# Kernel tuning notes

Hardware: AMD Instinct MI355X
Metric: run time of the kernel (lower is better)

The kernel has to match this reference:

```python
"""Hybrid YOCO-style decoder trunk: differential-attention self-decoder layer(s) followed by
stick-breaking cross-decoder layer(s) that all read one shared K/V computed from the
residual stream after the last differential layer. Sandwich RMSNorm around every sub-layer,
dense SwiGLU channel mixer in every layer, partial rotary (first quarter of each head dim,
theta=500000) on the differential attention only; stick-breaking uses no positional encoding.

Inputs: x (BATCH, SEQ, D_MODEL) float32 plus per-layer weights (see setup_inputs).
Output: (BATCH, SEQ, D_MODEL).
"""
import math
import jax, jax.numpy as jnp
from jax import lax

D_MODEL = 1024
BATCH = 4
SEQ = 4096
DEPTH = 2

N_A_LAYERS = max(1, DEPTH // 2)
N_B_LAYERS = DEPTH - N_A_LAYERS

A_HEADS = D_MODEL // 128
A_HEAD_DIM = 64
A_V_DIM = 2 * A_HEAD_DIM
A_QK_WIDTH = A_HEADS * 2 * A_HEAD_DIM
A_V_WIDTH = A_HEADS * A_V_DIM
LAMBDA_INIT_BASE = 0.8
LAMBDA_INIT_AMP = 0.6
LAMBDA_INIT_RATE = 0.3

ROPE_THETA = 500000.0
ROT_DIM = A_HEAD_DIM // 4

B_HEADS = D_MODEL // 64
B_HEAD_DIM = 64
B_WIDTH = B_HEADS * B_HEAD_DIM

D_FF = -(-8 * D_MODEL // (3 * 256)) * 256

Q_BLOCK = 128
EPS = 1e-6


def rms_norm(x, g):
    x32 = x.astype(jnp.float32)
    y = x32 * lax.rsqrt(jnp.mean(x32 * x32, axis=-1, keepdims=True) + EPS)
    return (y * g.astype(jnp.float32)).astype(x.dtype)


def rope_tables(seq):
    pos = jnp.arange(seq, dtype=jnp.float32)
    inv_freq = ROPE_THETA ** (-jnp.arange(0, ROT_DIM, 2, dtype=jnp.float32) / ROT_DIM)
    ang = pos[:, None] * inv_freq[None, :]
    return jnp.cos(ang), jnp.sin(ang)


def apply_partial_rope(t, cos, sin):
    half = ROT_DIM // 2
    t1 = t[..., :half].astype(jnp.float32)
    t2 = t[..., half:ROT_DIM].astype(jnp.float32)
    r1 = t1 * cos - t2 * sin
    r2 = t2 * cos + t1 * sin
    return jnp.concatenate([r1.astype(t.dtype), r2.astype(t.dtype), t[..., ROT_DIM:]], axis=-1)


def to_blocks(t):
    b, h, s, d = t.shape
    return t.reshape(b, h, s // Q_BLOCK, Q_BLOCK, d).transpose(2, 0, 1, 3, 4)


def from_blocks(o):
    nb, b, h, qb, d = o.shape
    return o.transpose(1, 0, 3, 2, 4).reshape(b, nb * qb, h, d)


def diff_attention(h, w_qkv, w_o, lq1, lk1, lq2, lk2, subln_g, lambda_init, cos, sin):
    b, s, _ = h.shape
    qkv = h @ w_qkv
    q, k, v = jnp.split(qkv, [A_QK_WIDTH, 2 * A_QK_WIDTH], axis=-1)
    q = q.reshape(b, s, 2 * A_HEADS, A_HEAD_DIM).transpose(0, 2, 1, 3)
    k = k.reshape(b, s, 2 * A_HEADS, A_HEAD_DIM).transpose(0, 2, 1, 3)
    v = v.reshape(b, s, A_HEADS, A_V_DIM).transpose(0, 2, 1, 3)
    q = apply_partial_rope(q, cos, sin)
    k = apply_partial_rope(k, cos, sin)
    f32 = jnp.float32
    lam = (jnp.exp(jnp.sum(lq1.astype(f32) * lk1.astype(f32)))
           - jnp.exp(jnp.sum(lq2.astype(f32) * lk2.astype(f32))) + lambda_init)
    scale = A_HEAD_DIM ** -0.5
    kpos = jnp.arange(s)
    n_blocks = s // Q_BLOCK

    def block(args):
        qb, start = args
        sc = jnp.einsum('bhqd,bhkd->bhqk', qb, k).astype(f32) * scale
        qpos = start + jnp.arange(Q_BLOCK)
        mask = kpos[None, :] <= qpos[:, None]
        p = jax.nn.softmax(jnp.where(mask, sc, -jnp.inf), axis=-1)
        p = p.reshape(b, A_HEADS, 2, Q_BLOCK, s)
        a = p[:, :, 0] - lam * p[:, :, 1]
        return jnp.einsum('bhqk,bhkd->bhqd', a.astype(v.dtype), v)

    o = lax.map(block, (to_blocks(q), jnp.arange(n_blocks) * Q_BLOCK))
    o = from_blocks(o)
    o = rms_norm(o, subln_g) * (1.0 - lambda_init)
    return o.reshape(b, s, A_V_WIDTH).astype(h.dtype) @ w_o


def stick_breaking_attention(h, w_q, w_o, k, v):
    b, s, _ = h.shape
    q = (h @ w_q).reshape(b, s, B_HEADS, B_HEAD_DIM).transpose(0, 2, 1, 3)
    f32 = jnp.float32
    scale = B_HEAD_DIM ** -0.5
    kpos = jnp.arange(s)
    n_blocks = s // Q_BLOCK

    def block(args):
        qb, start = args
        z = jnp.einsum('bhqd,bhkd->bhqk', qb, k).astype(f32) * scale
        qpos = start + jnp.arange(Q_BLOCK)
        mask = kpos[None, :] < qpos[:, None]
        log_beta = jax.nn.log_sigmoid(z)
        log_1m = jnp.where(mask, jax.nn.log_sigmoid(-z), 0.0)
        between = lax.cumsum(log_1m, axis=3, reverse=True) - log_1m
        a = jnp.where(mask, jnp.exp(log_beta + between), 0.0)
        return jnp.einsum('bhqk,bhkd->bhqd', a.astype(v.dtype), v)

    o = lax.map(block, (to_blocks(q), jnp.arange(n_blocks) * Q_BLOCK))
    o = from_blocks(o).reshape(b, s, B_WIDTH)
    return o @ w_o


def swiglu(h, w_gate_up, w_down):
    gate, up = jnp.split(h @ w_gate_up, 2, axis=-1)
    return (jax.nn.silu(gate) * up) @ w_down


def setup_inputs(seed: int = 0) -> dict:
    key = jax.random.key(seed)
    ks = jax.random.split(key, 24)
    f32 = jnp.float32

    def w(k, shape, fan_in):
        return jax.random.normal(k, shape, f32) * (fan_in ** -0.5)

    def gain(k, shape):
        return 1.0 + 0.02 * jax.random.normal(k, shape, f32)

    return {
        'x': jax.random.normal(ks[0], (BATCH, SEQ, D_MODEL), f32),
        'a_w_qkv': w(ks[1], (N_A_LAYERS, D_MODEL, 2 * A_QK_WIDTH + A_V_WIDTH), D_MODEL),
        'a_w_o': w(ks[2], (N_A_LAYERS, A_V_WIDTH, D_MODEL), A_V_WIDTH),
        'a_lambda_q1': 0.1 * jax.random.normal(ks[3], (N_A_LAYERS, A_HEAD_DIM), f32),
        'a_lambda_k1': 0.1 * jax.random.normal(ks[4], (N_A_LAYERS, A_HEAD_DIM), f32),
        'a_lambda_q2': 0.1 * jax.random.normal(ks[5], (N_A_LAYERS, A_HEAD_DIM), f32),
        'a_lambda_k2': 0.1 * jax.random.normal(ks[6], (N_A_LAYERS, A_HEAD_DIM), f32),
        'a_subln_g': gain(ks[7], (N_A_LAYERS, A_V_DIM)),
        'kv_norm_g': gain(ks[8], (D_MODEL,)),
        'kv_w': w(ks[9], (D_MODEL, 2 * B_WIDTH), D_MODEL),
        'b_w_q': w(ks[10], (N_B_LAYERS, D_MODEL, B_WIDTH), D_MODEL),
        'b_w_o': w(ks[11], (N_B_LAYERS, B_WIDTH, D_MODEL), B_WIDTH),
        'mix_pre_g': gain(ks[12], (DEPTH, D_MODEL)),
        'mix_post_g': gain(ks[13], (DEPTH, D_MODEL)),
        'ffn_pre_g': gain(ks[14], (DEPTH, D_MODEL)),
        'ffn_post_g': gain(ks[15], (DEPTH, D_MODEL)),
        'ffn_w_gate_up': w(ks[16], (DEPTH, D_MODEL, 2 * D_FF), D_MODEL),
        'ffn_w_down': w(ks[17], (DEPTH, D_FF, D_MODEL), D_FF),
    }


def reference(x, a_w_qkv, a_w_o, a_lambda_q1, a_lambda_k1, a_lambda_q2, a_lambda_k2,
              a_subln_g, kv_norm_g, kv_w, b_w_q, b_w_o, mix_pre_g, mix_post_g,
              ffn_pre_g, ffn_post_g, ffn_w_gate_up, ffn_w_down):
    b, s, _ = x.shape
    cos, sin = rope_tables(s)
    shared_k = None
    shared_v = None
    for layer in range(DEPTH):
        h = rms_norm(x, mix_pre_g[layer])
        if layer < N_A_LAYERS:
            lambda_init = LAMBDA_INIT_BASE - LAMBDA_INIT_AMP * math.exp(-LAMBDA_INIT_RATE * layer)
            m = diff_attention(h, a_w_qkv[layer], a_w_o[layer],
                               a_lambda_q1[layer], a_lambda_k1[layer],
                               a_lambda_q2[layer], a_lambda_k2[layer],
                               a_subln_g[layer], lambda_init, cos, sin)
        else:
            if shared_k is None:
                kv = rms_norm(x, kv_norm_g) @ kv_w
                kk, vv = jnp.split(kv, 2, axis=-1)
                shared_k = kk.reshape(b, s, B_HEADS, B_HEAD_DIM).transpose(0, 2, 1, 3)
                shared_v = vv.reshape(b, s, B_HEADS, B_HEAD_DIM).transpose(0, 2, 1, 3)
            j = layer - N_A_LAYERS
            m = stick_breaking_attention(h, b_w_q[j], b_w_o[j], shared_k, shared_v)
        x = x + rms_norm(m, mix_post_g[layer])
        f = swiglu(rms_norm(x, ffn_pre_g[layer]), ffn_w_gate_up[layer], ffn_w_down[layer])
        x = x + rms_norm(f, ffn_post_g[layer])
    return x
```

## Files before the change

### kernel.hip

```cpp
#include <hip/hip_runtime.h>
#include <hip/hip_cooperative_groups.h>
#include <cstdio>
#include <cstdint>
#include <cmath>
namespace cg = cooperative_groups;
namespace pg8 {
#define PG8_LAS __attribute__((address_space(3)))
typedef unsigned short bf16_t;
typedef short bf16x8 __attribute__((ext_vector_type(8)));
typedef float f32x4 __attribute__((ext_vector_type(4)));
typedef unsigned u32x4 __attribute__((ext_vector_type(4)));
constexpr int BM = 256, BK = 64, HALF = 128, HTB = HALF * BK * 2  , STAGE_BYTES = 8 * HTB, NXCD = 8, WGM = 8;

__host__ __device__ __forceinline__ int lds_byte(int r, int c) { const int st = (r >> 4) * 2 + (c >> 5), rr = r & 15, cc = c & 31, ob = rr * 64 + cc * 2; return st * 1024 + (ob ^ (((ob >> 9) & 1) << 5)); }
__host__ __device__ __forceinline__ void stage_rc(int b, int& R, int& C) { const int st = b / 1024, sb = b % 1024, swz = sb ^ (((sb >> 9) & 1) << 5); R = (st >> 1) * 16 + swz / 64; C = (st & 1) * 32 + (swz % 64) / 2; }
__host__ __device__ __forceinline__ int perm32(int rho) { const int n = rho >> 4, i = rho & 15; return 8 * (i >> 2) + 4 * n + (i & 3); }

struct Unit { int pm, pn; };
struct Gemm { const bf16_t* A; const bf16_t* Bt; int M, N, K, lda, ldb; };

struct StaticOrder {
    int nM, nN, nwg, G, c;
    __host__ __device__ void init(int M, int N, int G_, int c_) { nM = M / BM; nN = N / BM; nwg = nM * nN; G = G_; c = c_; }
    __host__ __device__ bool next(int i, Unit& u) const {
// ... 134 lines not shown
            PG8_WAIT_V(8); PG8_WAIT_L(0); PG8_BAR; PG8_MMA(1, 0, At, B0); PG8_MMA(1, 1, At, B1); PG8_BAR; PG8_SCHED;
            } else {
            PG8_LDB(B0, 0, 0); PG8_SCHED; PG8_LDA(At, 0, 0); PG8_STAGE(PG8_SA(1, 1), a1 + hstepA, voffA);
            PG8_WAIT_L(8); PG8_BAR; PG8_WAIT_L(0); PG8_MMA(0, 0, At, B0); PG8_BAR; PG8_SCHED;
            PG8_LDB(B1, 0, 1); PG8_STAGE(PG8_SB(0, 0), b2, voffB);
            PG8_BAR; PG8_WAIT_L(0); PG8_MMA(0, 1, At, B1); PG8_BAR;
            PG8_LDA(At, 0, 1); PG8_STAGE(PG8_SA(0, 0), a2, voffA);
            PG8_BAR; PG8_WAIT_L(0); PG8_MMA(1, 0, At, B0); PG8_BAR; PG8_SCHED;
            PG8_STAGE(PG8_SB(0, 1), b2 + hstepB, voffB);
            PG8_WAIT_V(6); PG8_BAR; PG8_MMA(1, 1, At, B1); PG8_BAR;
            PG8_LDB(B0, 1, 0); PG8_SCHED; PG8_LDA(At, 1, 0); PG8_STAGE(PG8_SA(0, 1), a2 + hstepA, voffA);
            PG8_WAIT_L(8); PG8_BAR; PG8_WAIT_L(0); PG8_MMA(0, 0, At, B0); PG8_BAR; PG8_SCHED;
            PG8_LDB(B1, 1, 1); PG8_STAGE(PG8_SB(1, 0), b3, voffB);
            PG8_BAR; PG8_WAIT_L(0); PG8_MMA(0, 1, At, B1); PG8_BAR;
            PG8_LDA(At, 1, 1); PG8_STAGE(PG8_SA(1, 0), a3, voffA);
            PG8_BAR; PG8_WAIT_L(0); PG8_MMA(1, 0, At, B0); PG8_BAR; PG8_SCHED;
            PG8_STAGE(PG8_SB(1, 1), b3 + hstepB, voffB);
            PG8_WAIT_V(6); PG8_BAR; PG8_MMA(1, 1, At, B1); PG8_BAR;
            }
        }
        if constexpr (ALIGN_EPI) { if (wr == 0) PG8_BAR; }
        if constexpr (!Epi::AFTER_DRAIN) { E(acc, cur, wr, wc, fr, fq); S.done(cur); }
        if (!has_next) break;
#pragma unroll
        for (int a = 0; a < 2; ++a)
#pragma unroll
            for (int b = 0; b < 2; ++b)
#pragma unroll
                for (int m = 0; m < 4; ++m)
#pragma unroll
                    for (int n = 0; n < 2; ++n) acc[a][b][m][n] = (f32x4){0.f, 0.f, 0.f, 0.f};
        cur = nxt; cA = nA; cB = nB; ++ui;
        if constexpr (ALIGN_EPI) { if (wr == 1) PG8_BAR; }
    }
    PG8_WAIT_V(0);
    if constexpr (!ALIGN_EPI) { if (wr == 0) PG8_BAR; }
    PG8_BAR;
    if constexpr (Epi::AFTER_DRAIN) { E.fused(acc, cur, wr, wc, fr, fq, lds, wid, lane); S.done(cur); }
#undef PG8_SA
#undef PG8_SB
#undef PG8_STAGE
#undef PG8_LDA
#undef PG8_LDB
#undef PG8_MMA
#undef PG8_WAIT_V
#undef PG8_WAIT_L
#undef PG8_BAR
#undef PG8_SCHED
}
}

namespace att {
#define ALAS __attribute__((address_space(3)))
typedef short bf16x8 __attribute__((ext_vector_type(8)));
typedef float f32x16 __attribute__((ext_vector_type(16)));
typedef float f32x4 __attribute__((ext_vector_type(4)));
typedef unsigned u32x4 __attribute__((ext_vector_type(4)));
typedef unsigned short bf16_t;
constexpr int SEQ = 4096, LDQ = 2048, LDV = 16384;
constexpr int KP = 144, VP = 144, KBUF = 64 * KP, VBUF = 128 * VP;
constexpr int OFF_K = 0, OFF_V = 2 * KBUF, OFF_WSF = OFF_V + 2 * VBUF, OFF_OST = OFF_WSF + 8 * 256, LDS_BYTES = OFF_OST + 8 * 8192;
__device__ __forceinline__ unsigned cvtpk(float lo, float hi) { unsigned r; asm("v_cvt_pk_bf16_f32 %0, %1, %2" : "=v"(r) : "v"(lo), "v"(hi)); return r; }
__device__ __forceinline__ float swap_max(float m) { auto rr = __builtin_amdgcn_permlane32_swap(__float_as_uint(m), __float_as_uint(m), false, false); return fmaxf(__uint_as_float(rr[0]), __uint_as_float(rr[1])); }
__device__ __forceinline__ float swap_sum(float m) { auto rr = __builtin_amdgcn_permlane32_swap(__float_as_uint(m), __float_as_uint(m), false, false); return __uint_as_float(rr[0]) + __uint_as_float(rr[1]); }
__device__ __forceinline__ float swap_other(float m, int hi) { auto rr = __builtin_amdgcn_permlane32_swap(__float_as_uint(m), __float_as_uint(m), false, false); return __uint_as_float(hi ? rr[0] : rr[1]); }
#define MFMA32(a, b, c) __builtin_amdgcn_mfma_f32_32x32x16_bf16((a), (b), (c), 0, 0, 0)


__device__ __forceinline__ void diff_unit(ALAS unsigned char* lds, const bf16_t* QK, const bf16_t* VT, bf16_t* O, int b, int hp, int u, float lam, const float* subg, float outscale) {
    int tid_ = threadIdx.x; asm volatile("" : "+v"(tid_));
    const int tid = tid_, lane = tid & 63, r32 = lane & 31, hi = lane >> 5, w = __builtin_amdgcn_readfirstlane(tid >> 6);
    const int q0 = 256 * u, NT = 4 * u + 4, qrel = 32 * w + r32;
    const size_t rowbase = (size_t)b * SEQ;
    ALAS float* wsf = (ALAS float*)(lds + OFF_WSF) + w * 64;
    const int srow = tid >> 3, sch = tid & 7;
    const int kperm = (r32 & ~12) | ((r32 & 4) << 1) | ((r32 & 8) >> 1);
    const unsigned kst = (unsigned)(srow * KP + sch * 16), vst = (unsigned)(srow * VP + sch * 16);
    unsigned svp[4][8];
#pragma unroll 1
    for (int hh = 0; hh < 2; ++hh) {
        const int hq = 2 * hp + hh;
        const bf16_t* Qw = QK + (rowbase + q0 + 32 * w + r32) * LDQ + hq * 64 + hi * 8;
        bf16x8 qr[4];
#pragma unroll
        for (int d0 = 0; d0 < 4; ++d0) qr[d0] = *(const bf16x8*)(Qw + d0 * 16);
        const bf16_t* Kg = QK + (rowbase + srow) * LDQ + 1024 + hq * 64 + sch * 8;
        const bf16_t* Vg = VT + (size_t)(hp * 128 + srow) * LDV + rowbase + sch * 8;
        u32x4 kr = *(const u32x4*)Kg, v0 = *(const u32x4*)Vg, v1 = *(const u32x4*)(Vg + (size_t)64 * LDV);
        *(ALAS u32x4*)(lds + OFF_K + kst) = kr; *(ALAS u32x4*)(lds + OFF_V + vst) = v0; *(ALAS u32x4*)(lds + OFF_V + 64 * VP + vst) = v1;
        __syncthreads();
        float mhat = 0.f, l = 0.f; f32x16 o[4]; f32x16 zero16;
#pragma unroll
        for (int i = 0; i < 4; ++i)
#pragma unroll
            for (int r = 0; r < 16; ++r) o[i][r] = 0.f;
#pragma unroll
        for (int r = 0; r < 16; ++r) zero16[r] = 0.f;
#pragma unroll 1
        for (int t = 0; t < NT; ++t) {
            const int buf = t & 1; const bool more = (t + 1 < NT);
            if (more) { kr = *(const u32x4*)(Kg + (size_t)(t + 1) * 64 * LDQ); v0 = *(const u32x4*)(Vg + (t + 1) * 64); v1 = *(const u32x4*)(Vg + (size_t)64 * LDV + (t + 1) * 64); }
            const int jb = t - (NT - 4);
            if (!(jb >= 0 && 64 * jb > 32 * w + 31)) {
                const ALAS unsigned char* Kl = lds + OFF_K + buf * KBUF + kperm * KP + hi * 16;
                f32x16 p0, p1;
#pragma unroll
                for (int d0 = 0; d0 < 4; ++d0) { const bf16x8 a0 = *(const ALAS bf16x8*)(Kl + d0 * 32), a1 = *(const ALAS bf16x8*)(Kl + 32 * KP + d0 * 32);
                    if (d0 == 0) { p0 = MFMA32(a0, qr[0], zero16); p1 = MFMA32(a1, qr[0], zero16); } else { p0 = MFMA32(a0, qr[d0], p0); p1 = MFMA32(a1, qr[d0], p1); } }
                if (jb >= 0) { const int kb0 = 64 * jb + 8 * hi;
#pragma unroll
                    for (int r = 0; r < 16; ++r) { const int key = kb0 + 16 * (r >> 3) + (r & 7); if (key > qrel) p0[r] = -INFINITY; if (key + 32 > qrel) p1[r] = -INFINITY; } }
                float rm = fmaxf(p0[0], p1[0]);
#pragma unroll
                for (int r = 1; r < 16; ++r) rm = fmaxf(rm, fmaxf(p0[r], p1[r]));
                rm = swap_max(rm);
                if (t == 0) { mhat = rm; }
                else if (__any(rm - mhat > 8.f)) {
                    const float dl = fmaxf(rm - mhat, 0.f); mhat += dl;
                    const float f = __builtin_amdgcn_exp2f(-dl); l *= f; if (hi == 0) wsf[r32] = f;
#pragma unroll
                    for (int g = 0; g < 4; ++g) { const f32x4 f4 = *(const ALAS f32x4*)(wsf + 8 * g + 4 * hi);
#pragma unroll
                        for (int i = 0; i < 4; ++i)
#pragma unroll
                            for (int e = 0; e < 4; ++e) o[i][4 * g + e] *= f4[e]; }
                }
                float ls = 0.f;
#pragma unroll
                for (int r = 0; r < 16; ++r) { p0[r] = __builtin_amdgcn_exp2f(p0[r] - mhat); p1[r] = __builtin_amdgcn_exp2f(p1[r] - mhat); ls += p0[r] + p1[r]; }
                l += ls;
                bf16x8 pa[4];
#pragma unroll
                for (int uu = 0; uu < 2; ++uu) { u32x4 a, c; a.x = cvtpk(p0[8 * uu], p0[8 * uu + 1]); a.y = cvtpk(p0[8 * uu + 2], p0[8 * uu + 3]); a.z = cvtpk(p0[8 * uu + 4], p0[8 * uu + 5]); a.w = cvtpk(p0[8 * uu + 6], p0[8 * uu + 7]);
                    c.x = cvtpk(p1[8 * uu], p1[8 * uu + 1]); c.y = cvtpk(p1[8 * uu + 2], p1[8 * uu + 3]); c.z = cvtpk(p1[8 * uu + 4], p1[8 * uu + 5]); c.w = cvtpk(p1[8 * uu + 6], p1[8 * uu + 7]);
                    pa[uu] = __builtin_bit_cast(bf16x8, a); pa[2 + uu] = __builtin_bit_cast(bf16x8, c); }
                const ALAS unsigned char* Vl = lds + OFF_V + buf * VBUF + r32 * VP + hi * 16;
                bf16x8 vb[2][4];
#pragma unroll
                for (int g = 0; g < 4; ++g) vb[0][g] = *(const ALAS bf16x8*)(Vl + g * 32);
                __builtin_amdgcn_sched_barrier(0);
#pragma unroll
                for (int i = 0; i < 4; ++i) {
                    if (i < 3) {
#pragma unroll
                        for (int g = 0; g < 4; ++g) vb[(i + 1) & 1][g] = *(const ALAS bf16x8*)(Vl + (i + 1) * 32 * VP + g * 32); }
#pragma unroll
                    for (int g = 0; g < 4; ++g) o[i] = MFMA32(pa[g], vb[i & 1][g], o[i]);
                    __builtin_amdgcn_sched_barrier(0);
                }
            }
            if (more) { const int nb = buf ^ 1; *(ALAS u32x4*)(lds + OFF_K + nb * KBUF + kst) = kr; *(ALAS u32x4*)(lds + OFF_V + nb * VBUF + vst) = v0; *(ALAS u32x4*)(lds + OFF_V + nb * VBUF + 64 * VP + vst) = v1; }
            __syncthreads();
        }
        l = swap_sum(l);
        if (hi == 0) wsf[r32] = 1.f / l;
#pragma unroll
        for (int g = 0; g < 4; ++g) { const f32x4 f4 = *(const ALAS f32x4*)(wsf + 8 * g + 4 * hi);
#pragma unroll
            for (int i = 0; i < 4; ++i)
#pragma unroll
                for (int e = 0; e < 4; ++e) o[i][4 * g + e] *= f4[e]; }
        if (hh == 0) {
#pragma unroll
            for (int i = 0; i < 4; ++i)
#pragma unroll
                for (int j = 0; j < 8; ++j) svp[i][j] = cvtpk(o[i][2 * j], o[i][2 * j + 1]);
        } else {
            float gg[4];
#pragma unroll
            for (int i = 0; i < 4; ++i) gg[i] = subg[32 * i + r32] * outscale;
            ALAS bf16_t* stg = (ALAS bf16_t*)(lds + OFF_OST) + w * 4096;
#pragma unroll
            for (int r = 0; r < 16; ++r) {
                float c[4], part = 0.f;
#pragma unroll
                for (int i = 0; i < 4; ++i) { const float s0 = __uint_as_float((r & 1) ? (svp[i][r >> 1] & 0xffff0000u) : (svp[i][r >> 1] << 16)); c[i] = s0 - lam * o[i][r]; part += c[i] * c[i]; }
                part += __shfl_xor(part, 1); part += __shfl_xor(part, 2); part += __shfl_xor(part, 4); part += __shfl_xor(part, 8); part += __shfl_xor(part, 16);
                const float rstd = __builtin_amdgcn_rsqf(part * (1.f / 128.f) + 1e-6f);
                const int row = (r & 3) + 8 * (r >> 2) + 4 * hi;
#pragma unroll
                for (int i = 0; i < 4; ++i) stg[row * 128 + 32 * i + r32] = (bf16_t)(cvtpk(c[i] * rstd * gg[i], 0.f) & 0xffffu);
            }
            const ALAS bf16_t* sp = stg + (lane >> 4) * 128 + (lane & 15) * 8;
            bf16_t* gp = O + (rowbase + q0 + 32 * w + (lane >> 4)) * LDQ + hp * 128 + (lane & 15) * 8;
#pragma unroll 1
            for (int it = 0; it < 8; ++it) { const u32x4 v = *(const ALAS u32x4*)sp; *(u32x4*)gp = v; sp += 4 * 128; gp += 4 * LDQ; }
        }
    }
}

__device__ __forceinline__ void sb_unit(ALAS unsigned char* lds, const bf16_t* QK, const bf16_t* VT, bf16_t* O, int b, int h, int u) {
    int tid_ = threadIdx.x; asm volatile("" : "+v"(tid_));
    const int tid = tid_, lane = tid & 63, r32 = lane & 31, hi = lane >> 5, w = __builtin_amdgcn_readfirstlane(tid >> 6);
    const int q0 = 256 * u, NT = 4 * u + 4, qrel = 32 * w + r32;
    const size_t rowbase = (size_t)b * SEQ;
    const int srow = tid >> 3, sch = tid & 7;
    const int kperm = (r32 & ~12) | ((r32 & 4) << 1) | ((r32 & 8) >> 1);
    const unsigned kst = (unsigned)(srow * KP + sch * 16), vst = (unsigned)(srow * VP + sch * 16);
    const bf16_t* Qw = QK + (rowbase + q0 + 32 * w + r32) * LDQ + h * 64 + hi * 8;
    bf16x8 qr[4];
#pragma unroll
    for (int d0 = 0; d0 < 4; ++d0) qr[d0] = *(const bf16x8*)(Qw + d0 * 16);
    const bf16_t* Kg = QK + (rowbase + srow) * LDQ + 1024 + h * 64 + sch * 8;
    const bf16_t* Vg = VT + (size_t)(h * 64 + srow) * LDV + rowbase + sch * 8;
    u32x4 kr = *(const u32x4*)(Kg + (size_t)(NT - 1) * 64 * LDQ), v0 = *(const u32x4*)(Vg + (NT - 1) * 64);
    *(ALAS u32x4*)(lds + OFF_K + kst) = kr; *(ALAS u32x4*)(lds + OFF_V + vst) = v0;
    __syncthreads();
    float R = 0.f; f32x16 o[2];
#pragma unroll
    for (int i = 0; i < 2; ++i)
#pragma unroll
        for (int r = 0; r < 16; ++r) o[i][r] = 0.f;
    bool wdone = false;
#pragma unroll 1
    for (int t = NT - 1, it = 0; ; --t, ++it) {
        const int buf = it & 1; const bool more = (t > 0);
        if (more) { kr = *(const u32x4*)(Kg + (size_t)(t - 1) * 64 * LDQ); v0 = *(const u32x4*)(Vg + (t - 1) * 64); }
        const int jb = t - (NT - 4);
        if (!wdone && !(jb >= 0 && 64 * jb > 32 * w + 30)) {
            const ALAS unsigned char* Kl = lds + OFF_K + buf * KBUF + kperm * KP + hi * 16;
            f32x16 y0, y1;
#pragma unroll
            for (int r = 0; r < 16; ++r) { y0[r] = 0.f; y1[r] = 0.f; }
#pragma unroll
            for (int d0 = 0; d0 < 4; ++d0) { const bf16x8 a0 = *(const ALAS bf16x8*)(Kl + d0 * 32), a1 = *(const ALAS bf16x8*)(Kl + 32 * KP + d0 * 32);
                y0 = MFMA32(a0, qr[d0], y0); y1 = MFMA32(a1, qr[d0], y1); }
            if (jb >= 0) { const int kb0 = 64 * jb + 8 * hi;
#pragma unroll
                for (int r = 0; r < 16; ++r) { const int key = kb0 + 16 * (r >> 3) + (r & 7); if (key >= qrel) y0[r] = -INFINITY; if (key + 32 >= qrel) y1[r] = -INFINITY; } }
            f32x16 L0, L1;
#pragma unroll
            for (int r = 0; r < 16; ++r) { L0[r] = -(fmaxf(y0[r], 0.f) + __builtin_amdgcn_logf(1.f + __builtin_amdgcn_exp2f(-fabsf(y0[r])))); L1[r] = -(fmaxf(y1[r], 0.f) + __builtin_amdgcn_logf(1.f + __builtin_amdgcn_exp2f(-fabsf(y1[r])))); }
            float G[4], Gp[4];
#pragma unroll
            for (int uu = 0; uu < 2; ++uu) { float a = 0.f, c = 0.f;
#pragma unroll
                for (int j = 0; j < 8; ++j) { a += L0[8 * uu + j]; c += L1[8 * uu + j]; }
                G[uu] = a; G[2 + uu] = c; }
#pragma unroll
            for (int g = 0; g < 4; ++g) Gp[g] = swap_other(G[g], hi);
            float T[4];
#pragma unroll
            for (int g = 0; g < 4; ++g) T[g] = G[g] + Gp[g];
            float base[4]; { float aft = R;
#pragma unroll
                for (int g = 3; g >= 0; --g) { base[g] = aft + (hi == 0 ? Gp[g] : 0.f); aft += T[g]; }
                R = aft; }
#pragma unroll
            for (int uu = 0; uu < 2; ++uu) { float a0 = base[uu], a1 = base[2 + uu];
#pragma unroll
                for (int j = 7; j >= 0; --j) { const int r = 8 * uu + j; const float l0 = L0[r], l1 = L1[r];
                    y0[r] = __builtin_amdgcn_exp2f(y0[r] + l0 + a0); a0 += l0; y1[r] = __builtin_amdgcn_exp2f(y1[r] + l1 + a1); a1 += l1; } }
            bf16x8 pa[4];
#pragma unroll
            for (int uu = 0; uu < 2; ++uu) { u32x4 a, c; a.x = cvtpk(y0[8 * uu], y0[8 * uu + 1]); a.y = cvtpk(y0[8 * uu + 2], y0[8 * uu + 3]); a.z = cvtpk(y0[8 * uu + 4], y0[8 * uu + 5]); a.w = cvtpk(y0[8 * uu + 6], y0[8 * uu + 7]);
                c.x = cvtpk(y1[8 * uu], y1[8 * uu + 1]); c.y = cvtpk(y1[8 * uu + 2], y1[8 * uu + 3]); c.z = cvtpk(y1[8 * uu + 4], y1[8 * uu + 5]); c.w = cvtpk(y1[8 * uu + 6], y1[8 * uu + 7]);
                pa[uu] = __builtin_bit_cast(bf16x8, a); pa[2 + uu] = __builtin_bit_cast(bf16x8, c); }
            const ALAS unsigned char* Vl = lds + OFF_V + buf * VBUF + r32 * VP + hi * 16;
#pragma unroll
            for (int i = 0; i < 2; ++i)
#pragma unroll
                for (int g = 0; g < 4; ++g) { const bf16x8 vb = *(const ALAS bf16x8*)(Vl + i * 32 * VP + g * 32); o[i] = MFMA32(pa[g], vb, o[i]); }
            wdone = __all(R < -150.f);
        }
        if (more) { const int nb = buf ^ 1; *(ALAS u32x4*)(lds + OFF_K + nb * KBUF + kst) = kr; *(ALAS u32x4*)(lds + OFF_V + nb * VBUF + vst) = v0; }
        const int alld = __syncthreads_and(wdone ? 1 : 0);
        if (!more || alld) break;
    }
    ALAS bf16_t* stg = (ALAS bf16_t*)(lds + OFF_OST) + w * 4096;
#pragma unroll
    for (int r = 0; r < 16; ++r) { const int row = (r & 3) + 8 * (r >> 2) + 4 * hi;
#pragma unroll
        for (int i = 0; i < 2; ++i) stg[row * 64 + 32 * i + r32] = (bf16_t)(cvtpk(o[i][r], 0.f) & 0xffffu); }
    const ALAS bf16_t* sp = stg + (lane >> 3) * 64 + (lane & 7) * 8;
    bf16_t* gp = O + (rowbase + q0 + 32 * w + (lane >> 3)) * LDQ + h * 64 + (lane & 7) * 8;
#pragma unroll 1
    for (int it = 0; it < 4; ++it) { const u32x4 v = *(const ALAS u32x4*)sp; *(u32x4*)gp = v; sp += 8 * 64; gp += 8 * LDQ; }
}
#undef MFMA32
}

#define LAS __attribute__((address_space(3)))
typedef unsigned short bf16;
typedef unsigned v4u __attribute__((ext_vector_type(4)));
typedef float f32x4 __attribute__((ext_vector_type(4)));
constexpr int NWAVES = 8;
constexpr int BATCH = 4, SEQ = 4096, D = 1024, M = BATCH * SEQ, FF = 2816;
constexpr float EPS = 1e-6f;
constexpr float C2 = 0.125f * 1.4426950408889634f;
constexpr size_t MiB = 1u << 20;
constexpr size_t WS_ROPE = 1 * MiB;
constexpr size_t WS_WQK0 = 2 * MiB, WS_WV0 = 6 * MiB, WS_WO0 = 8 * MiB, WS_WGU0 = 10 * MiB, WS_WD0 = 21 * MiB;
constexpr size_t WS_WQK1 = 27 * MiB, WS_WV1 = 31 * MiB, WS_WO1 = 33 * MiB, WS_WGU1 = 35 * MiB, WS_WD1 = 46 * MiB;
constexpr size_t WS_XN = 54 * MiB, WS_QK = 86 * MiB, WS_VT = 150 * MiB, WS_H = 86 * MiB, WS_MF = 182 * MiB, WS_END = 246 * MiB;
constexpr int LDS_BYTES = 147456;

__device__ __forceinline__ unsigned f2bf(float f) { unsigned u = __builtin_bit_cast(unsigned, f); return (u + 0x7fffu + ((u >> 16) & 1u)) >> 16; }
__device__ __forceinline__ unsigned pk2(float lo, float hi) { return f2bf(lo) | (f2bf(hi) << 16); }
__device__ __forceinline__ float wave_sum(float v) {
#pragma unroll
    for (int o = 1; o < 64; o <<= 1) v += __shfl_xor(v, o);
    return v;
}
struct Args { const float* in[18]; float* out; unsigned char* ws; };
typedef const __attribute__((address_space(4))) Args* KArgs;
__device__ __forceinline__ KArgs get_args() { auto p = __builtin_amdgcn_kernarg_segment_ptr(); asm volatile("" : "+s"(p)); return (KArgs)p; }

__device__ __forceinline__ void tr_item(const float* W, int ldw, int scol0, int k0, const float* g, float scale, bf16* WT, int K, int drow0, LAS float* scr, int lane) {
#pragma unroll 8
    for (int i = 0; i < 32; ++i) { const int kk = 2 * i + (lane >> 5); const float gg = g ? g[k0 + kk] * scale : scale; scr[kk * 33 + (lane & 31)] = W[(size_t)(k0 + kk) * ldw + scol0 + (lane & 31)] * gg; }
    asm volatile("s_waitcnt lgkmcnt(0)" ::: "memory");
    const int c = lane & 7;
#pragma unroll
    for (int j = 0; j < 4; ++j) { const int n = (lane >> 3) + 8 * j; const LAS float* s = scr + (8 * c) * 33 + n;
        v4u o; o.x = pk2(s[0 * 33], s[1 * 33]); o.y = pk2(s[2 * 33], s[3 * 33]); o.z = pk2(s[4 * 33], s[5 * 33]); o.w = pk2(s[6 * 33], s[7 * 33]);
        *(v4u*)(WT + (size_t)(drow0 + n) * K + k0 + 8 * c) = o; }
    asm volatile("s_waitcnt lgkmcnt(0)" ::: "memory");
}
struct Seg { const float* W; const float* g; bf16* dst; int ldw, K, nout, mode, scol; float scale; };
__device__ __forceinline__ Seg make_seg(KArgs ka, int s) {
    unsigned char* ws = ka->ws; Seg r;
    const float* gpre0 = ka->in[12]; const float* gpre1 = ka->in[12] + D; const float* gf0 = ka->in[14]; const float* gf1 = ka->in[14] + D;
    switch (s) {
    case 0:  r = Seg{ka->in[1], gpre0, (bf16*)(ws + WS_WQK0), 3072, D, 1024, 0, 0, C2}; break;
    case 1:  r = Seg{ka->in[1], gpre0, (bf16*)(ws + WS_WQK0) + (size_t)1024 * D, 3072, D, 1024, 0, 1024, 1.f}; break;
    case 2:  r = Seg{ka->in[1], gpre0, (bf16*)(ws + WS_WV0), 3072, D, 1024, 0, 2048, 1.f}; break;
    case 3:  r = Seg{ka->in[2], nullptr, (bf16*)(ws + WS_WO0), 1024, D, 1024, 0, 0, 1.f}; break;
    case 4:  r = Seg{ka->in[16], gf0, (bf16*)(ws + WS_WGU0), 2 * FF, D, 2 * FF, 1, 0, 1.f}; break;
    case 5:  r = Seg{ka->in[17], nullptr, (bf16*)(ws + WS_WD0), 1024, FF, 1024, 0, 0, 1.f}; break;
    case 6:  r = Seg{ka->in[10], gpre1, (bf16*)(ws + WS_WQK1), 1024, D, 1024, 0, 0, C2}; break;
    case 7:  r = Seg{ka->in[9], ka->in[8], (bf16*)(ws + WS_WQK1) + (size_t)1024 * D, 2048, D, 1024, 0, 0, 1.f}; break;
    case 8:  r = Seg{ka->in[9], ka->in[8], (bf16*)(ws + WS_WV1), 2048, D, 1024, 0, 1024, 1.f}; break;
    case 9:  r = Seg{ka->in[11], nullptr, (bf16*)(ws + WS_WO1), 1024, D, 1024, 0, 0, 1.f}; break;
    case 10: r = Seg{ka->in[16] + (size_t)D * 2 * FF, gf1, (bf16*)(ws + WS_WGU1), 2 * FF, D, 2 * FF, 1, 0, 1.f}; break;
    default: r = Seg{ka->in[17] + (size_t)FF * D, nullptr, (bf16*)(ws + WS_WD1), 1024, FF, 1024, 0, 0, 1.f}; break;
    }
    return r;
}
constexpr int NSEG = 12;

template <int MODE  >
__device__ __forceinline__ void row_phase(const float* xin, const float* mf, const float* g, float* out, bf16* XN, int gw, int NGW, int lane_) {
    int lane = lane_; asm volatile("" : "+v"(lane));
    for (int m = gw; m < M; m += NGW) {
        const f32x4* xr = (const f32x4*)(xin + (size_t)m * D) + lane;
        f32x4 x[4];
#pragma unroll
        for (int j = 0; j < 4; ++j) x[j] = xr[64 * j];
        if (MODE != 0) {
            const f32x4* mr = (const f32x4*)(mf + (size_t)m * D) + lane; const f32x4* gr = (const f32x4*)g + lane;
            f32x4 v[4]; float s = 0.f;
#pragma unroll
            for (int j = 0; j < 4; ++j) { v[j] = mr[64 * j]; s += (v[j].x * v[j].x + v[j].y * v[j].y) + (v[j].z * v[j].z + v[j].w * v[j].w); }
            const float rstd = 1.f / sqrtf(wave_sum(s) * (1.f / D) + EPS);
            f32x4* orow = (f32x4*)(out + (size_t)m * D) + lane;
#pragma unroll
            for (int j = 0; j < 4; ++j) { x[j] = x[j] + v[j] * rstd * gr[64 * j]; orow[64 * j] = x[j]; }
        }
        if (MODE != 2) {
            float s2 = 0.f;
#pragma unroll
            for (int j = 0; j < 4; ++j) s2 += (x[j].x * x[j].x + x[j].y * x[j].y) + (x[j].z * x[j].z + x[j].w * x[j].w);
            const float r2 = 1.f / sqrtf(wave_sum(s2) * (1.f / D) + EPS);
            unsigned long long* o8 = (unsigned long long*)(XN + (size_t)m * D) + lane;
#pragma unroll
            for (int j = 0; j < 4; ++j) o8[64 * j] = (unsigned long long)pk2(x[j].x * r2, x[j].y * r2) | ((unsigned long long)pk2(x[j].z * r2, x[j].w * r2) << 32);
        }
    }
}


template <int layer>
__device__ __forceinline__ void layer_body(LAS unsigned char* lds, cg::grid_group& grid, int G, int bx, int vcu, int gw, int NGW, int lane) {
#define WSB (get_args()->ws)
#define XN ((bf16*)(WSB + WS_XN))
#define QK ((bf16*)(WSB + WS_QK))
#define VT ((bf16*)(WSB + WS_VT))
#define HB ((bf16*)(WSB + WS_H))
#define MF ((float*)(WSB + WS_MF))
#define Wqk ((const bf16*)(WSB + (layer ? WS_WQK1 : WS_WQK0)))
#define Wv ((const bf16*)(WSB + (layer ? WS_WV1 : WS_WV0)))
#define Wo ((const bf16*)(WSB + (layer ? WS_WO1 : WS_WO0)))
#define Wgu ((const bf16*)(WSB + (layer ? WS_WGU1 : WS_WGU0)))
#define Wd ((const bf16*)(WSB + (layer ? WS_WD1 : WS_WD0)))
    {
        pg8::Gemm g{XN, Wqk, M, 2048, D, D, D}; pg8::StaticOrder S; S.init(M, 2048, G, bx);
#ifndef NO_G1
        pg8::EpiBf16<layer == 0> E{QK, 2048, (const float*)(WSB + WS_ROPE)}; pg8::gemm_phase<pg8::EpiBf16<layer == 0>, pg8::StaticOrder, true, true>(lds, g, S, E);
#endif
#ifndef NO_GV
        pg8::Gemm g2{Wv, XN, 1024, M, D, D, D}; pg8::StaticOrder S2; S2.init(1024, M, G, bx);
        pg8::EpiBf16<false> E2{VT, M, nullptr}; pg8::gemm_phase<pg8::EpiBf16<false>, pg8::StaticOrder, true, true>(lds, g2, S2, E2);
#endif
    }
    grid.sync();
    if (layer == 0) {
        KArgs ka = get_args();
        float d1 = wave_sum(ka->in[3][lane] * ka->in[4][lane]), d2 = wave_sum(ka->in[5][lane] * ka->in[6][lane]);
        const float lam = expf(d1) - expf(d2) + 0.2f;
#ifndef NO_DIFF
        for (int p = vcu; p < 256; p += G) { const int bh = p >> 3, s = p & 7;
            att::diff_unit(lds, QK, VT, QK, bh >> 3, bh & 7, s, lam, get_args()->in[7], 0.8f);
            att::diff_unit(lds, QK, VT, QK, bh >> 3, bh & 7, 15 - s, lam, get_args()->in[7], 0.8f); }
#endif
    } else {
#ifndef NO_SB
        for (int p = vcu; p < 1024; p += G) { const int bh = p >> 4; att::sb_unit(lds, QK, VT, QK, bh >> 4, bh & 15, p & 15); }
#endif
    }
    grid.sync();
#ifndef NO_GO
    { pg8::Gemm g{QK, Wo, M, D, D, 2048, D}; pg8::StaticOrder S; S.init(M, D, G, bx); pg8::EpiF32 E{MF, D}; pg8::gemm_phase<pg8::EpiF32, pg8::StaticOrder, true, true>(lds, g, S, E); }
#endif
    grid.sync();
    { KArgs ka = get_args(); row_phase<1>(layer ? ka->out : ka->in[0], MF, ka->in[13] + layer * D, ka->out, XN, gw, NGW, lane); }
    grid.sync();
#ifndef NO_GU
    { pg8::Gemm g{XN, Wgu, M, 2 * FF, D, D, D}; pg8::StaticOrder S; S.init(M, 2 * FF, G, bx); pg8::EpiSwiglu E{HB, FF}; pg8::gemm_phase<pg8::EpiSwiglu, pg8::StaticOrder, true, true>(lds, g, S, E); }
#endif
    grid.sync();
#ifndef NO_GD
    { pg8::Gemm g{HB, Wd, M, D, FF, FF, FF}; pg8::StaticOrder S; S.init(M, D, G, bx); pg8::EpiF32 E{MF, D}; pg8::gemm_phase<pg8::EpiF32, pg8::StaticOrder, true, true>(lds, g, S, E); }
#endif
    grid.sync();
    { KArgs ka = get_args(); if (layer == 0) row_phase<1>(ka->out, MF, ka->in[15], ka->out, XN, gw, NGW, lane);
      else row_phase<2>(ka->out, MF, ka->in[15] + D, ka->out, XN, gw, NGW, lane); }
    if (layer == 0) grid.sync();
#undef XN
#undef QK
#undef VT
#undef HB
#undef MF
#undef Wqk
#undef Wv
#undef Wo
#undef Wgu
#undef Wd
#undef WSB
}

__global__ void __launch_bounds__(NWAVES * 64, 2) fwd_mega(Args a) {
    extern __shared__ __attribute__((aligned(16))) unsigned char lds_raw[];
    cg::grid_group grid = cg::this_grid();
    LAS unsigned char* lds = (LAS unsigned char*)lds_raw;
    const int tid = threadIdx.x, lane = tid & 63, wave = __builtin_amdgcn_readfirstlane(tid >> 6);
    const int G = gridDim.x, bx = blockIdx.x;
    const int vcu = (G % 8 == 0) ? (bx % 8) * (G / 8) + bx / 8 : bx;
    const int gw = vcu * NWAVES + wave, NGW = G * NWAVES;

    {
        KArgs ka = get_args(); unsigned char* ws = ka->ws; bf16* XN = (bf16*)(ws + WS_XN); float* rope = (float*)(ws + WS_ROPE); const float* x = ka->in[0];
        LAS float* scr = (LAS float*)(lds + wave * 16384);
        int total = 0;
        for (int s = 0; s < NSEG; ++s) { const Seg sg = make_seg(ka, s); total += (sg.K / 64) * (sg.nout / 32); }
        for (int it0 = gw; it0 < total; it0 += NGW) {
            int it = it0;
            for (int s = 0; s < NSEG; ++s) { const Seg sg = make_seg(ka, s); const int nblk = sg.nout / 32, n_it = (sg.K / 64) * nblk;
                if (it < n_it) { const int kb = it / nblk, nb = it % nblk, d0 = 32 * nb;
                    int scol = sg.scol + d0;
                    if (sg.mode == 1) { const int pn = d0 >> 8, bj = (d0 >> 7) & 1, jj = d0 & 127; scol = bj * FF + 128 * pn + jj; }
                    const float sc = sg.scale;
                    tr_item(sg.W, sg.ldw, scol, 64 * kb, sg.g, sc, sg.dst, sg.K, d0, scr, lane); break; }
                it -= n_it; }
        }
        const float invf[8] = {1.0f, 0.1939227432012558f, 0.03760603070259094f, 0.007292664609849453f, 0.0014142135623842478f, 0.00027424818836152554f, 5.3182957344688475e-05f, 1.0313385246263351e-05f};
        for (int idx = bx * (NWAVES * 64) + tid; idx < SEQ * 8; idx += G * NWAVES * 64) {
            const int pos = idx >> 3, i = idx & 7;
            float fr = 1.0f;
#pragma unroll
            for (int k = 0; k < 8; ++k) if (i == k) fr = invf[k];
            const float angf = (float)pos * fr; const double ang = (double)angf;
            const double kq = __builtin_rint(ang * 0.63661977236758134308); const long kk = (long)kq;
            const double r = (ang - kq * 1.57079632679489655800) - kq * 6.12323399573676603587e-17;
            const double r2 = r * r;
            const double sn = r * (1.0 + r2 * (-1.0 / 6 + r2 * (1.0 / 120 + r2 * (-1.0 / 5040 + r2 * (1.0 / 362880 + r2 * (-1.0 / 39916800 + r2 * (1.0 / 6227020800.0)))))));
            const double cs = 1.0 + r2 * (-0.5 + r2 * (1.0 / 24 + r2 * (-1.0 / 720 + r2 * (1.0 / 40320 + r2 * (-1.0 / 3628800 + r2 * (1.0 / 479001600.0))))));
            const int qd = (int)(kk & 3);
            const double c = (qd == 0) ? cs : (qd == 1) ? -sn : (qd == 2) ? -cs : sn;
            const double s = (qd == 0) ? sn : (qd == 1) ? cs : (qd == 2) ? -sn : -cs;
            rope[pos * 16 + i] = (float)c; rope[pos * 16 + 8 + i] = (float)s;
        }
        row_phase<0>(x, nullptr, nullptr, nullptr, XN, gw, NGW, lane);
    }
    grid.sync();

    layer_body<0>(lds, grid, G, bx, vcu, gw, NGW, lane);
    layer_body<1>(lds, grid, G, bx, vcu, gw, NGW, lane);
}

extern "C" void kernel_launch(void* const* d_in, const int* in_sizes, int n_in, void* d_out, int out_size, void* d_ws, size_t ws_size, hipStream_t stream) {
    static int grid = 0;
    if (grid == 0) {
        if (n_in != 18 || in_sizes[0] != M * D || out_size != M * D || ws_size < WS_END) { fprintf(stderr, "kernel_launch: unexpected shapes (n_in %d, in0 %d, out %d, ws %zu)\n", n_in, n_in > 0 ? in_sizes[0] : -1, out_size, ws_size); grid = -1; return; }
        int dev = 0, cus = 0, per_cu = 0;
        hipGetDevice(&dev); hipDeviceGetAttribute(&cus, hipDeviceAttributeMultiprocessorCount, dev);
        if (hipFuncSetAttribute((const void*)fwd_mega, hipFuncAttributeMaxDynamicSharedMemorySize, LDS_BYTES) != hipSuccess) { fprintf(stderr, "kernel_launch: hipFuncSetAttribute failed\n"); grid = -1; return; }
        if (hipOccupancyMaxActiveBlocksPerMultiprocessor(&per_cu, (const void*)fwd_mega, NWAVES * 64, LDS_BYTES) != hipSuccess || per_cu < 1) { fprintf(stderr, "kernel_launch: occupancy query says %d\n", per_cu); per_cu = 1; }
        (void)hipGetLastError();
        grid = cus * 1;
    }
    if (grid < 0) return;
    Args a{};
    for (int i = 0; i < 18; ++i) a.in[i] = (const float*)d_in[i];
    a.out = (float*)d_out; a.ws = (unsigned char*)d_ws;
    void* args[] = {&a};
    hipError_t e = hipLaunchCooperativeKernel((const void*)fwd_mega, dim3(grid), dim3(NWAVES * 64), args, LDS_BYTES, stream);
    if (e != hipSuccess) fprintf(stderr, "kernel_launch: cooperative launch failed: %s (grid %d)\n", hipGetErrorString(e), grid);
}
```

Baseline: 1.788 ms.

## Replace cooperative grid syncs with hierarchical per-XCD atomic barrier

Swaps the cooperative-groups grid.sync calls between the layer phases for a custom two-level barrier. Blocks first arrive on a per-XCD counter, then one leader per XCD arrives on a top-level counter, and release flows back through per-XCD generation words. The goal is to cut the latency and cross-die atomic traffic of full-grid synchronisation. In exchange it adds a hipMemsetAsync of the control region on every launch and spin loops with a timeout fallback. Correctness depends on all blocks registering before the first barrier, and the probe macros for duplicated work are off by default.

```diff
diff --git a/kernel.hip b/kernel.hip
--- a/kernel.hip
+++ b/kernel.hip
@@ -460,10 +460,87 @@
     for (int o = 1; o < 64; o <<= 1) v += __shfl_xor(v, o);
     return v;
 }
+#ifdef PROBE_SYNC2
+#define GSYNC() do { xcd_barrier(mk_bar(lds)); xcd_barrier(mk_bar(lds)); } while (0)
+#else
+#define GSYNC() xcd_barrier(mk_bar(lds))
+#endif
 struct Args { const float* in[18]; float* out; unsigned char* ws; };
 typedef const __attribute__((address_space(4))) Args* KArgs;
 __device__ __forceinline__ KArgs get_args() { auto p = __builtin_amdgcn_kernarg_segment_ptr(); asm volatile("" : "+s"(p)); return (KArgs)p; }
 
+#define XB_TMO      128
+#define XB_XCNT(j)  (256  + 64 * (j))
+#define XB_XSUB(j)  (1280 + 64 * (j))
+#define XB_XGEN(j)  (2304 + 64 * (j))
+#define XB_TOP      3328
+#define XB_TOPGEN   3392
+#define XCD_BAR_WORDS 3456
+#define XB_SPIN_CAP (1u << 18)
+
+__device__ __forceinline__ unsigned xb_ld(unsigned* p)              { return __hip_atomic_load(p, __ATOMIC_RELAXED, __HIP_MEMORY_SCOPE_AGENT); }
+__device__ __forceinline__ unsigned xb_add(unsigned* p, unsigned v) { return __hip_atomic_fetch_add(p, v, __ATOMIC_RELAXED, __HIP_MEMORY_SCOPE_AGENT); }
+__device__ __forceinline__ unsigned xb_xcc_id() { return (unsigned)__builtin_amdgcn_s_getreg((3 << 11) | 20) & 0xFu; }
+#define XB_SPIN(cond, bar) do { unsigned _sp = 0; while (cond) { __builtin_amdgcn_s_sleep(1); \
+    if ((++_sp & 255u) == 0u) { if (xb_ld(&(bar)[XB_TMO])) break; if (_sp > XB_SPIN_CAP) { atomicAdd(&(bar)[XB_TMO], 1u); break; } } } } while (0)
+
+struct XcdBarrier {
+    unsigned* bar; unsigned x;
+    volatile LAS unsigned* st;
+};
+
+__device__ __forceinline__ XcdBarrier xcd_barrier_post(unsigned* bar, volatile LAS unsigned* st) {
+    XcdBarrier b; b.bar = bar; b.x = xb_xcc_id(); b.st = st;
+    if (threadIdx.x == 0) (void)xb_add(&bar[XB_XCNT(b.x)], 1u);
+    return b;
+}
+__device__ __forceinline__ void xcd_barrier_complete(unsigned* bar, unsigned x, unsigned& nloc, unsigned& nx) {
+    const unsigned G = gridDim.x * gridDim.y * gridDim.z;
+    unsigned sum, cnt, mine, sp = 0u;
+    for (;;) {
+        sum = 0u; cnt = 0u; mine = 0u;
+#pragma unroll
+        for (unsigned j = 0; j < 16; ++j) { const unsigned c = xb_ld(&bar[XB_XCNT(j)]); sum += c; cnt += (c > 0u) ? 1u : 0u; mine = (j == x) ? c : mine; }
+        if (sum == G) break;
+        __builtin_amdgcn_s_sleep(1);
+        if ((++sp & 255u) == 0u) { if (xb_ld(&bar[XB_TMO])) break; if (sp > XB_SPIN_CAP) { atomicAdd(&bar[XB_TMO], 1u); break; } }
+    }
+    nloc = mine > 0u ? mine : 1u; nx = cnt > 0u ? cnt : 1u;
+}
+
+__device__ __forceinline__ void xcd_barrier(const XcdBarrier& b) {
+    asm volatile("s_waitcnt vmcnt(0)" ::: "memory");
+    __syncthreads();
+    if (threadIdx.x == 0) {
+        unsigned* bar = b.bar;
+        __builtin_amdgcn_s_waitcnt(0);
+        unsigned nloc = b.st[0], nx = b.st[1];
+        if (nloc == 0u) { xcd_barrier_complete(bar, b.x, nloc, nx); b.st[0] = nloc; b.st[1] = nx; }
+        const unsigned old = xb_add(&bar[XB_XSUB(b.x)], 1u);
+        const unsigned gen = old / nloc;
+        if (old + 1u == (gen + 1u) * nloc) {
+            __builtin_amdgcn_fence(__ATOMIC_RELEASE, "agent");
+            asm volatile("s_waitcnt vmcnt(0)" ::: "memory");
+            const unsigned og = xb_add(&bar[XB_TOP], 1u);
+            const unsigned tg = og / nx;
+            if (og + 1u == (tg + 1u) * nx) xb_add(&bar[XB_TOPGEN], 1u);
+            else XB_SPIN(xb_ld(&bar[XB_TOPGEN]) == tg, bar);
+            __builtin_amdgcn_fence(__ATOMIC_ACQUIRE, "agent");
+            xb_add(&bar[XB_XGEN(b.x)], 1u);
+            asm volatile("s_waitcnt vmcnt(0)" ::: "memory");
+        } else {
+            XB_SPIN(xb_ld(&bar[XB_XGEN(b.x)]) == gen, bar);
+            __builtin_amdgcn_fence(__ATOMIC_ACQUIRE, "agent");
+            asm volatile("s_waitcnt vmcnt(0)" ::: "memory");
+        }
+    }
+    __syncthreads();
+}
+
+constexpr size_t WS_CTL = 0, CTL_ZERO_BYTES = 65536;
+constexpr int CW_BAR = 4096;
+constexpr int MISC_OFF = 131072 + 320;
+__device__ __forceinline__ XcdBarrier mk_bar(LAS unsigned char* lds) { XcdBarrier b; b.bar = (unsigned*)(get_args()->ws + WS_CTL) + CW_BAR; b.x = xb_xcc_id(); b.st = (volatile LAS unsigned*)(lds + MISC_OFF) + 8; return b; }
 __device__ __forceinline__ void tr_item(const float* W, int ldw, int scol0, int k0, const float* g, float scale, bf16* WT, int K, int drow0, LAS float* scr, int lane) {
 #pragma unroll 8
     for (int i = 0; i < 32; ++i) { const int kk = 2 * i + (lane >> 5); const float gg = g ? g[k0 + kk] * scale : scale; scr[kk * 33 + (lane & 31)] = W[(size_t)(k0 + kk) * ldw + scol0 + (lane & 31)] * gg; }
@@ -551,39 +628,47 @@
         pg8::EpiBf16<false> E2{VT, M, nullptr}; pg8::gemm_phase<pg8::EpiBf16<false>, pg8::StaticOrder, true, true>(lds, g2, S2, E2);
 #endif
     }
-    grid.sync();
+    GSYNC();
     if (layer == 0) {
         KArgs ka = get_args();
         float d1 = wave_sum(ka->in[3][lane] * ka->in[4][lane]), d2 = wave_sum(ka->in[5][lane] * ka->in[6][lane]);
         const float lam = expf(d1) - expf(d2) + 0.2f;
 #ifndef NO_DIFF
+#ifdef PROBE_DIFF2
+        for (int p = vcu; p < 256; p += G) { const int bh = p >> 3, s = p & 7;
+            att::diff_unit(lds, QK, VT, (bf16*)MF, bh >> 3, bh & 7, s, lam, get_args()->in[7], 0.8f);
+            att::diff_unit(lds, QK, VT, (bf16*)MF, bh >> 3, bh & 7, 15 - s, lam, get_args()->in[7], 0.8f); }
+#endif
         for (int p = vcu; p < 256; p += G) { const int bh = p >> 3, s = p & 7;
             att::diff_unit(lds, QK, VT, QK, bh >> 3, bh & 7, s, lam, get_args()->in[7], 0.8f);
             att::diff_unit(lds, QK, VT, QK, bh >> 3, bh & 7, 15 - s, lam, get_args()->in[7], 0.8f); }
 #endif
     } else {
 #ifndef NO_SB
+#ifdef PROBE_SB2
+        for (int p = vcu; p < 1024; p += G) { const int bh = p >> 4; att::sb_unit(lds, QK, VT, (bf16*)MF, bh >> 4, bh & 15, p & 15); }
+#endif
         for (int p = vcu; p < 1024; p += G) { const int bh = p >> 4; att::sb_unit(lds, QK, VT, QK, bh >> 4, bh & 15, p & 15); }
 #endif
     }
-    grid.sync();
+    GSYNC();
 #ifndef NO_GO
     { pg8::Gemm g{QK, Wo, M, D, D, 2048, D}; pg8::StaticOrder S; S.init(M, D, G, bx); pg8::EpiF32 E{MF, D}; pg8::gemm_phase<pg8::EpiF32, pg8::StaticOrder, true, true>(lds, g, S, E); }
 #endif
-    grid.sync();
+    GSYNC();
     { KArgs ka = get_args(); row_phase<1>(layer ? ka->out : ka->in[0], MF, ka->in[13] + layer * D, ka->out, XN, gw, NGW, lane); }
-    grid.sync();
+    GSYNC();
 #ifndef NO_GU
     { pg8::Gemm g{XN, Wgu, M, 2 * FF, D, D, D}; pg8::StaticOrder S; S.init(M, 2 * FF, G, bx); pg8::EpiSwiglu E{HB, FF}; pg8::gemm_phase<pg8::EpiSwiglu, pg8::StaticOrder, true, true>(lds, g, S, E); }
 #endif
-    grid.sync();
+    GSYNC();
 #ifndef NO_GD
     { pg8::Gemm g{HB, Wd, M, D, FF, FF, FF}; pg8::StaticOrder S; S.init(M, D, G, bx); pg8::EpiF32 E{MF, D}; pg8::gemm_phase<pg8::EpiF32, pg8::StaticOrder, true, true>(lds, g, S, E); }
 #endif
-    grid.sync();
+    GSYNC();
     { KArgs ka = get_args(); if (layer == 0) row_phase<1>(ka->out, MF, ka->in[15], ka->out, XN, gw, NGW, lane);
       else row_phase<2>(ka->out, MF, ka->in[15] + D, ka->out, XN, gw, NGW, lane); }
-    if (layer == 0) grid.sync();
+    if (layer == 0) GSYNC();
 #undef XN
 #undef QK
 #undef VT
@@ -603,6 +688,9 @@
     LAS unsigned char* lds = (LAS unsigned char*)lds_raw;
     const int tid = threadIdx.x, lane = tid & 63, wave = __builtin_amdgcn_readfirstlane(tid >> 6);
     const int G = gridDim.x, bx = blockIdx.x;
+    for (int u = tid; u < (LDS_BYTES - 131072) / 4; u += NWAVES * 64) ((LAS unsigned*)(lds + 131072))[u] = 0u;
+    __syncthreads();
+    (void)xcd_barrier_post((unsigned*)(get_args()->ws + WS_CTL) + CW_BAR, (volatile LAS unsigned*)(lds + MISC_OFF) + 8);
     const int vcu = (G % 8 == 0) ? (bx % 8) * (G / 8) + bx / 8 : bx;
     const int gw = vcu * NWAVES + wave, NGW = G * NWAVES;
 
@@ -658,6 +746,7 @@
         grid = cus * 1;
     }
     if (grid < 0) return;
+    if (hipMemsetAsync((char*)d_ws + WS_CTL, 0, CTL_ZERO_BYTES, stream) != hipSuccess) { fprintf(stderr, "kernel_launch: hipMemsetAsync failed\n"); return; }
     Args a{};
     for (int i = 0; i < 18; ++i) a.in[i] = (const float*)d_in[i];
     a.out = (float*)d_out; a.ws = (unsigned char*)d_ws;
```

After: 1.520 ms. 1.18x faster.
